# Optimization experiments

Hardware: AMD Instinct MI355X
Metric: run time of the kernel (lower is better)

The kernel has to match this reference:

```python
"""Two-layer hybrid decoder trunk (interleaved token mixers, post-norm DeepNorm, adaLN conditioning).

Layer i uses token mixer (i mod 2): 0 -> forgetting attention (FoX), 1 -> sliding-window GQA with
learned attention sinks and partial rotary. Every token mixer is followed by a gated ConvFFN channel
mixer. Every sub-layer is x <- LayerNorm(alpha * x + (1 + gate) * F(x * (1 + scale) + shift)), where
(shift, scale, gate) come from the per-sequence conditioning vector c.

Inputs:  x (BATCH, SEQ, D_MODEL) f32, c (BATCH, D_MODEL) f32, positions (BATCH, SEQ) int32, weights.
Output:  (BATCH, SEQ, D_MODEL).
"""
import jax, jax.numpy as jnp
from jax import lax

D_MODEL = 2048
BATCH = 8
SEQ = 2048
DEPTH = 2

N_MIXERS = 2
N_FOX = (DEPTH + 1) // 2
N_SWA = DEPTH // 2
Q_BLOCK = 128

FOX_HEADS = 16
FOX_HEAD_DIM = D_MODEL // FOX_HEADS
FOX_WIDTH = FOX_HEADS * FOX_HEAD_DIM

SWA_HEAD_DIM = 64
SWA_Q_HEADS = D_MODEL // SWA_HEAD_DIM
SWA_KV_HEADS = SWA_Q_HEADS // 8
SWA_GROUP = SWA_Q_HEADS // SWA_KV_HEADS
SWA_WINDOW = 128
ROPE_THETA = 500000.0
ROPE_DIM = SWA_HEAD_DIM // 4

D_FF = 5632
CONV_WIDTH = 3

DEEPNORM_ALPHA = (2.0 * DEPTH) ** 0.25
DEEPNORM_BETA = (8.0 * DEPTH) ** -0.25
LN_EPS = 1e-5
ADA_SCALE = 0.2
MAX_POS_OFFSET = 4096


def layer_norm(x, g, b):
    xf = x.astype(jnp.float32)
    mu = jnp.mean(xf, axis=-1, keepdims=True)
    var = jnp.mean(jnp.square(xf - mu), axis=-1, keepdims=True)
    y = (xf - mu) * lax.rsqrt(var + LN_EPS)
    return (y * g.astype(jnp.float32) + b.astype(jnp.float32)).astype(x.dtype)


def rope_partial(t, pos):
    inv_freq = ROPE_THETA ** (-jnp.arange(0, ROPE_DIM, 2, dtype=jnp.float32) / ROPE_DIM)
    ang = pos.astype(jnp.float32)[..., None] * inv_freq
    cos = jnp.cos(ang)[:, :, None, :]
    sin = jnp.sin(ang)[:, :, None, :]
    tr = t[..., :ROPE_DIM].astype(jnp.float32)
    t1, t2 = tr[..., :ROPE_DIM // 2], tr[..., ROPE_DIM // 2:]
    rot = jnp.concatenate([t1 * cos - t2 * sin, t2 * cos + t1 * sin], axis=-1)
    return jnp.concatenate([rot.astype(t.dtype), t[..., ROPE_DIM:]], axis=-1)


def fox_attention(h, w_in, b_f, w_o):
    """Forgetting attention: softmax(q k^T / sqrt(d) + C_t - C_s) v, C = cumsum log sigmoid(forget logits)."""
    B, S, _ = h.shape
    H, dh = FOX_HEADS, FOX_HEAD_DIM
    proj = h @ w_in
    q = proj[..., :FOX_WIDTH].reshape(B, S, H, dh)
    k = proj[..., FOX_WIDTH:2 * FOX_WIDTH].reshape(B, S, H, dh)
    v = proj[..., 2 * FOX_WIDTH:3 * FOX_WIDTH].reshape(B, S, H, dh)
    f_logit = proj[..., 3 * FOX_WIDTH:] + b_f
    log_f = jax.nn.log_sigmoid(f_logit.astype(jnp.float32))
    cum = jnp.cumsum(log_f, axis=1).transpose(0, 2, 1)
    nb = S // Q_BLOCK
    q_blocks = q.reshape(B, nb, Q_BLOCK, H, dh).transpose(1, 0, 2, 3, 4)
    cq_blocks = cum.reshape(B, H, nb, Q_BLOCK).transpose(2, 0, 1, 3)
    key_pos = jnp.arange(S)
    scale = FOX_HEAD_DIM ** -0.5

    def one_block(args):
        qb, cqb, bi = args
        s = jnp.einsum('bqhd,bkhd->bhqk', qb, k).astype(jnp.float32) * scale
        s = s + cqb[..., None] - cum[:, :, None, :]
        q_pos = bi * Q_BLOCK + jnp.arange(Q_BLOCK)
        causal = key_pos[None, :] <= q_pos[:, None]
        s = jnp.where(causal, s, -jnp.inf)
        p = jax.nn.softmax(s, axis=-1).astype(v.dtype)
        return jnp.einsum('bhqk,bkhd->bqhd', p, v)

    o = lax.map(one_block, (q_blocks, cq_blocks, jnp.arange(nb)))
    o = o.transpose(1, 0, 2, 3, 4).reshape(B, S, FOX_WIDTH)
    return o @ w_o


def swa_attention(h, pos, w_in, sinks, w_o):
    """Causal sliding-window GQA (window 128) with per-head sink logits, banded 128-blocks."""
    B, S, _ = h.shape
    Hq, Hk, G, dh = SWA_Q_HEADS, SWA_KV_HEADS, SWA_GROUP, SWA_HEAD_DIM
    proj = h @ w_in
    q = proj[..., :Hq * dh].reshape(B, S, Hq, dh)
    k = proj[..., Hq * dh:(Hq + Hk) * dh].reshape(B, S, Hk, dh)
    v = proj[..., (Hq + Hk) * dh:].reshape(B, S, Hk, dh)
    q = rope_partial(q, pos)
    k = rope_partial(k, pos)
    nb = S // Q_BLOCK
    qb = q.reshape(B, nb, Q_BLOCK, Hk, G, dh)

    def band(t):
        tb = t.reshape(B, nb, Q_BLOCK, Hk, dh)
        prev = jnp.concatenate([jnp.zeros_like(tb[:, :1]), tb[:, :-1]], axis=1)
        return jnp.concatenate([prev, tb], axis=2)

    kb, vb = band(k), band(v)
    s = jnp.einsum('bnqhgd,bnkhd->bnhgqk', qb, kb).astype(jnp.float32) * (dh ** -0.5)
    qi = jnp.arange(Q_BLOCK)[:, None]
    kj = jnp.arange(2 * Q_BLOCK)[None, :]
    rel = qi + Q_BLOCK - kj
    key_abs = (jnp.arange(nb) * Q_BLOCK)[:, None] - Q_BLOCK + kj
    mask = (rel >= 0)[None] & (rel < SWA_WINDOW)[None] & (key_abs[:, None, :] >= 0)
    s = jnp.where(mask[None, :, None, None], s, -jnp.inf)
    sink = jnp.broadcast_to(sinks.astype(jnp.float32).reshape(1, 1, Hk, G, 1, 1), s.shape[:-1] + (1,))
    p = jax.nn.softmax(jnp.concatenate([s, sink], axis=-1), axis=-1)[..., :-1].astype(v.dtype)
    o = jnp.einsum('bnhgqk,bnkhd->bnqhgd', p, vb).reshape(B, S, Hq * dh)
    return o @ w_o


def conv_ffn(h, w_up, conv_w, conv_b, w_down):
    """Gated MLP with causal depthwise conv (width 3) between up-projection and SiLU gate."""
    S = h.shape[1]
    u = h @ w_up
    up = jnp.pad(u, ((0, 0), (CONV_WIDTH - 1, 0), (0, 0)))
    u = sum(up[:, j:j + S] * conv_w[j] for j in range(CONV_WIDTH)) + conv_b
    g, val = u[..., :D_FF], u[..., D_FF:]
    return (jax.nn.silu(g) * val) @ w_down


def setup_inputs(seed: int = 0) -> dict:
    key = jax.random.key(seed)
    ks = jax.random.split(key, 20)
    f32 = jnp.float32
    n = lambda k, shape, s: (jax.random.normal(k, shape, f32) * s)
    D = D_MODEL
    x = n(ks[0], (BATCH, SEQ, D), 1.0)
    c = n(ks[1], (BATCH, D), 1.0)
    offset = jax.random.randint(ks[2], (BATCH, 1), 0, MAX_POS_OFFSET, dtype=jnp.int32)
    positions = (offset + jnp.arange(SEQ, dtype=jnp.int32)[None, :]).astype(jnp.int32)
    fox_w_in = n(ks[3], (N_FOX, D, 3 * FOX_WIDTH + FOX_HEADS), D ** -0.5)
    fox_b_f = n(ks[4], (N_FOX, FOX_HEADS), 0.1)
    fox_w_o = n(ks[5], (N_FOX, FOX_WIDTH, D), FOX_WIDTH ** -0.5 * DEEPNORM_BETA)
    swa_w_in = n(ks[6], (N_SWA, D, (SWA_Q_HEADS + 2 * SWA_KV_HEADS) * SWA_HEAD_DIM), D ** -0.5)
    swa_sinks = n(ks[7], (N_SWA, SWA_Q_HEADS), 0.5)
    swa_w_o = n(ks[8], (N_SWA, SWA_Q_HEADS * SWA_HEAD_DIM, D), (SWA_Q_HEADS * SWA_HEAD_DIM) ** -0.5 * DEEPNORM_BETA)
    ada_w = n(ks[9], (DEPTH, D, 6 * D), ADA_SCALE * D ** -0.5)
    ada_b = n(ks[10], (DEPTH, 6 * D), 0.02)
    ffn_w_up = n(ks[11], (DEPTH, D, 2 * D_FF), D ** -0.5)
    ffn_conv_w = n(ks[12], (DEPTH, CONV_WIDTH, 2 * D_FF), CONV_WIDTH ** -0.5)
    ffn_conv_b = n(ks[13], (DEPTH, 2 * D_FF), 0.02)
    ffn_w_down = n(ks[14], (DEPTH, D_FF, D), D_FF ** -0.5 * DEEPNORM_BETA)
    ln_mix_g = 1.0 + n(ks[15], (DEPTH, D), 0.02)
    ln_mix_b = n(ks[16], (DEPTH, D), 0.02)
    ln_ffn_g = 1.0 + n(ks[17], (DEPTH, D), 0.02)
    ln_ffn_b = n(ks[18], (DEPTH, D), 0.02)
    return {"x": x, "c": c, "positions": positions,
            "fox_w_in": fox_w_in, "fox_b_f": fox_b_f, "fox_w_o": fox_w_o,
            "swa_w_in": swa_w_in, "swa_sinks": swa_sinks, "swa_w_o": swa_w_o,
            "ada_w": ada_w, "ada_b": ada_b,
            "ffn_w_up": ffn_w_up, "ffn_conv_w": ffn_conv_w, "ffn_conv_b": ffn_conv_b, "ffn_w_down": ffn_w_down,
            "ln_mix_g": ln_mix_g, "ln_mix_b": ln_mix_b, "ln_ffn_g": ln_ffn_g, "ln_ffn_b": ln_ffn_b}


def reference(x, c, positions, fox_w_in, fox_b_f, fox_w_o, swa_w_in, swa_sinks, swa_w_o,
              ada_w, ada_b, ffn_w_up, ffn_conv_w, ffn_conv_b, ffn_w_down,
              ln_mix_g, ln_mix_b, ln_ffn_g, ln_ffn_b):
    c_act = jax.nn.silu(c)
    for i in range(DEPTH):
        mod = c_act @ ada_w[i] + ada_b[i]
        sh1, sc1, g1, sh2, sc2, g2 = jnp.split(mod[:, None, :], 6, axis=-1)
        h = x * (1.0 + sc1) + sh1
        j = i // N_MIXERS
        if i % N_MIXERS == 0:
            y = fox_attention(h, fox_w_in[j], fox_b_f[j], fox_w_o[j])
        else:
            y = swa_attention(h, positions, swa_w_in[j], swa_sinks[j], swa_w_o[j])
        x = layer_norm(DEEPNORM_ALPHA * x + (1.0 + g1) * y, ln_mix_g[i], ln_mix_b[i])
        h = x * (1.0 + sc2) + sh2
        y = conv_ffn(h, ffn_w_up[i], ffn_conv_w[i], ffn_conv_b[i], ffn_w_down[i])
        x = layer_norm(DEEPNORM_ALPHA * x + (1.0 + g2) * y, ln_ffn_g[i], ln_ffn_b[i])
    return x
```

## Files before the change

### kernel.hip

```cpp
#include <hip/hip_runtime.h>
#include <hip/hip_cooperative_groups.h>
#include <cstdio>
#include <cstdint>
#include <cmath>
namespace cg = cooperative_groups;
typedef __attribute__((address_space(3))) unsigned long long* ptab_t;
__device__ __forceinline__ const void* ldp(ptab_t ptab, int i) { const unsigned long long v = ptab[i];
    const unsigned lo = __builtin_amdgcn_readfirstlane((unsigned)v), hi = __builtin_amdgcn_readfirstlane((unsigned)(v >> 32)); return (const void*)(const __attribute__((address_space(1))) void*)(((unsigned long long)hi << 32) | lo); }
constexpr size_t WSO_MOD = (size_t)1 << 20, WSO_STATS = ((size_t)1 << 20) + 786432, WSO_Z = (size_t)264 << 20, WSO_UBUF = (size_t)4 << 20, WSO_Q = (size_t)392 << 20;
__device__ __forceinline__ int opaque_tid() { int t = threadIdx.x; asm volatile("" : "+v"(t)); return t & 511; }
namespace pg8 {
#define PG8_LAS __attribute__((address_space(3)))
typedef unsigned short bf16_t;
typedef short bf16x8 __attribute__((ext_vector_type(8)));
typedef float f32x4 __attribute__((ext_vector_type(4)));
typedef unsigned u32x4 __attribute__((ext_vector_type(4)));
typedef unsigned u32x2 __attribute__((ext_vector_type(2)));
constexpr int BM = 256, BK = 64, HALF = 128, HTB = HALF * BK * 2  , STAGE_BYTES = 8 * HTB, NXCD = 8, WGM = 8;

__host__ __device__ __forceinline__ int lds_byte(int r, int c) { const int st = (r >> 4) * 2 + (c >> 5), rr = r & 15, cc = c & 31, ob = rr * 64 + cc * 2; return st * 1024 + (ob ^ (((ob >> 9) & 1) << 5)); }
__host__ __device__ __forceinline__ void stage_rc(int b, int& R, int& C) { const int st = b / 1024, sb = b % 1024, swz = sb ^ (((sb >> 9) & 1) << 5); R = (st >> 1) * 16 + swz / 64; C = (st & 1) * 32 + (swz % 64) / 2; }
__host__ __device__ __forceinline__ int perm32(int rho) { const int n = rho >> 4, i = rho & 15; return 8 * (i >> 2) + 4 * n + (i & 3); }

struct Unit { int pm, pn; };
// ... 468 lines not shown
#undef MASKT
#undef SEAM_K0
#undef HALF_STEP
}
#undef ROW
#undef VMW
#undef VMWN
#undef SLOAD_H
#undef SWRITE_HK
#undef SWRITE_HV
#undef SWRITE_H
}
namespace swa {
typedef unsigned short bf16;
typedef short bf16x8 __attribute__((ext_vector_type(8)));
typedef short s16x4 __attribute__((ext_vector_type(4)));
typedef float f32x16 __attribute__((ext_vector_type(16)));
typedef float f32x4 __attribute__((ext_vector_type(4)));
typedef unsigned u32x4 __attribute__((ext_vector_type(4)));
#define SLAS __attribute__((address_space(3)))
using fox::cvtpk;
constexpr int QKVP = 2560, OP = 2048, KROW = 144;
constexpr int LDS_K = 0, LDS_V = 256 * KROW, LDS_WS = LDS_V + 256 * 64 * 2, LDS_BYTES = LDS_WS + 8 * 256;
__device__ __forceinline__ int v_st2(int k, int c) { const int kk = (k & ~0xC) | ((k & 4) << 1) | ((k & 8) >> 1); return ((kk >> 3) * 2 + (c >> 5)) * 512 + ((kk & 7) * 32 + (c & 31)) * 2; }
__device__ __forceinline__ float bf_lo(unsigned w) { return __uint_as_float(w << 16); }
__device__ __forceinline__ float bf_hi(unsigned w) { return __uint_as_float(w & 0xffff0000u); }
__device__ __forceinline__ u32x4 rope8(u32x4 own, u32x4 oth, const float* tab, bool second) {
    const f32x4 c0 = *(const f32x4*)(tab), c1 = *(const f32x4*)(tab + 4), s0 = *(const f32x4*)(tab + 8), s1 = *(const f32x4*)(tab + 12);
    const float sg = second ? 1.f : -1.f;
    float cs[8] = {c0[0], c0[1], c0[2], c0[3], c1[0], c1[1], c1[2], c1[3]}, sn[8] = {s0[0], s0[1], s0[2], s0[3], s1[0], s1[1], s1[2], s1[3]};
    u32x4 r;
#pragma unroll
    for (int i = 0; i < 4; ++i) { const float a0 = bf_lo(own[i]), a1 = bf_hi(own[i]), b0 = bf_lo(oth[i]), b1 = bf_hi(oth[i]);
        const float o0 = a0 * cs[2 * i] + sg * b0 * sn[2 * i], o1 = a1 * cs[2 * i + 1] + sg * b1 * sn[2 * i + 1];
        r[i] = fox::cvtpk(o0, o1); }
    return r;
}
__device__ __forceinline__ void unit(int b, int n, int hk, const bf16* QKV, bf16* O, const float* rope, const float* sinks, char* lds) {
    const int tid = opaque_tid(), wid = __builtin_amdgcn_readfirstlane(tid >> 6), lane = tid & 63, r32 = lane & 31, hi = lane >> 5;
    const bf16* base = QKV + (size_t)(b * 2048) * QKVP;
    SLAS char* l3 = (SLAS char*)lds;
#pragma unroll
    for (int i = 0; i < 4; ++i) { const int row = i * 64 + (tid >> 3), c = tid & 7, s = 128 * (n - 1) + row; const bool valid = s >= 0;
        u32x4 kv = {0u, 0u, 0u, 0u}, vv = {0u, 0u, 0u, 0u};
        if (valid) { kv = *(const u32x4*)(base + (size_t)s * QKVP + 2048 + hk * 64 + 8 * c); vv = *(const u32x4*)(base + (size_t)s * QKVP + 2304 + hk * 64 + 8 * c); }
        u32x4 ot; ot[0] = __shfl_xor(kv[0], 1); ot[1] = __shfl_xor(kv[1], 1); ot[2] = __shfl_xor(kv[2], 1); ot[3] = __shfl_xor(kv[3], 1);
        if (c < 2 && valid) kv = rope8(kv, ot, rope + (size_t)(b * 2048 + s) * 16, c == 1);
        *(SLAS u32x4*)(l3 + LDS_K + row * KROW + c * 16) = kv;
        *(SLAS u32x4*)(l3 + LDS_V + v_st2(row, 8 * c)) = vv; }
    __syncthreads();
    const int hq = hk * 8 + wid;
    const float sinkL = sinks[hq] * 1.4426950408889634f;
    constexpr float C2 = 0.125f * 1.4426950408889634f;
    const int vb0 = LDS_V + fox::v_rd_base(lane);
    SLAS float* li_l = (SLAS float*)(l3 + LDS_WS + wid * 256);
    for (int c4 = 0; c4 < 4; ++c4) {
        const int qrow = b * 2048 + 128 * n + 32 * c4 + r32;
        bf16x8 qr[4];
#pragma unroll
        for (int ks = 0; ks < 4; ++ks) qr[ks] = *(const bf16x8*)(base + (size_t)(128 * n + 32 * c4 + r32) * QKVP + hq * 64 + 16 * ks + 8 * hi);
        { u32x4 own = __builtin_bit_cast(u32x4, qr[0]); u32x4 ot; ot[0] = __shfl_xor(own[0], 32); ot[1] = __shfl_xor(own[1], 32); ot[2] = __shfl_xor(own[2], 32); ot[3] = __shfl_xor(own[3], 32);
          own = rope8(own, ot, rope + (size_t)qrow * 16, hi == 1); qr[0] = __builtin_bit_cast(bf16x8, own); }
        f32x16 p[5];
#pragma unroll
        for (int jb = 0; jb < 5; ++jb) { p[jb] = f32x16{};
            const SLAS char* kp = l3 + LDS_K + (32 * c4 + 32 * jb + r32) * KROW + hi * 16;
#pragma unroll
            for (int ks = 0; ks < 4; ++ks) { const bf16x8 a = *(const SLAS bf16x8*)(kp + ks * 32); p[jb] = __builtin_amdgcn_mfma_f32_32x32x16_bf16(a, qr[ks], p[jb], 0, 0, 0); } }
        float mx = sinkL;
#pragma unroll
        for (int jb = 0; jb < 5; ++jb) { const bool dead = (n == 0) && (c4 + jb < 4);
#pragma unroll
            for (int r = 0; r < 16; ++r) { const int rel = r32 + 128 - 32 * jb - fox::crow(r, hi); const bool ok = ((unsigned)rel < 128u) && !dead;
                const float t = ok ? p[jb][r] * C2 : -__builtin_inff(); p[jb][r] = t; mx = fmaxf(mx, t); } }
        { auto rr = __builtin_amdgcn_permlane32_swap(__float_as_uint(mx), __float_as_uint(mx), false, false); mx = fmaxf(__uint_as_float(rr[0]), __uint_as_float(rr[1])); }
        float ps = 0.f;
#pragma unroll
        for (int jb = 0; jb < 5; ++jb)
#pragma unroll
            for (int r = 0; r < 16; ++r) { const float e = __builtin_amdgcn_exp2f(p[jb][r] - mx); p[jb][r] = e; ps += e; }
        { auto rr = __builtin_amdgcn_permlane32_swap(__float_as_uint(ps), __float_as_uint(ps), false, false); ps = __uint_as_float(rr[0]) + __uint_as_float(rr[1]); }
        ps += __builtin_amdgcn_exp2f(sinkL - mx);
        f32x16 o[2]; o[0] = f32x16{}; o[1] = f32x16{};
#pragma unroll
        for (int jb = 0; jb < 5; ++jb) { bf16x8 pa0, pa1; PK4(p[jb], 0, pa0); PK4(p[jb], 8, pa1);
            const SLAS char* vp = l3 + vb0 + (2 * c4 + 2 * jb) * 2048;
#pragma unroll
            for (int d0 = 0; d0 < 2; ++d0) {
                const s16x4 l0 = __builtin_bit_cast(s16x4, __builtin_amdgcn_ds_read_tr16_b64_v4i16((SLAS s16x4*)(vp + d0 * 512)));
                const s16x4 h0 = __builtin_bit_cast(s16x4, __builtin_amdgcn_ds_read_tr16_b64_v4i16((SLAS s16x4*)(vp + d0 * 512 + 1024)));
                const s16x4 l1 = __builtin_bit_cast(s16x4, __builtin_amdgcn_ds_read_tr16_b64_v4i16((SLAS s16x4*)(vp + d0 * 512 + 2048)));
                const s16x4 h1 = __builtin_bit_cast(s16x4, __builtin_amdgcn_ds_read_tr16_b64_v4i16((SLAS s16x4*)(vp + d0 * 512 + 3072)));
                o[d0] = __builtin_amdgcn_mfma_f32_32x32x16_bf16(pa0, (bf16x8){l0[0], l0[1], l0[2], l0[3], h0[0], h0[1], h0[2], h0[3]}, o[d0], 0, 0, 0);
                o[d0] = __builtin_amdgcn_mfma_f32_32x32x16_bf16(pa1, (bf16x8){l1[0], l1[1], l1[2], l1[3], h1[0], h1[1], h1[2], h1[3]}, o[d0], 0, 0, 0); } }
        if (hi == 0) li_l[r32] = ps;
        asm volatile("s_waitcnt lgkmcnt(0)" ::: "memory");
        bf16* Ow = O + (size_t)(b * 2048 + 128 * n + 32 * c4) * OP + hq * 64;
#pragma unroll
        for (int r = 0; r < 16; ++r) { const int orow = fox::crow(r, hi); const float rl = __builtin_amdgcn_rcpf(li_l[orow]);
#pragma unroll
            for (int d0 = 0; d0 < 2; ++d0) { const float v = o[d0][r] * rl; const float vn = __shfl_xor(v, 1);
                if ((r32 & 1) == 0) *(unsigned*)(Ow + (size_t)orow * OP + d0 * 32 + r32) = fox::cvtpk(v, vn); } }
        asm volatile("s_waitcnt lgkmcnt(0)" ::: "memory");
    }
    __syncthreads();
}
}
#define LAS __attribute__((address_space(3)))
typedef unsigned short bf16_t;
typedef float f32x4 __attribute__((ext_vector_type(4)));
typedef unsigned u32x4 __attribute__((ext_vector_type(4)));
typedef unsigned u32x2 __attribute__((ext_vector_type(2)));
typedef short bf16x8 __attribute__((ext_vector_type(8)));
constexpr int M = 16384, DM = 2048, SEQ = 2048, NB = 8, DFF = 5632, NFIN = 6160, NSIN = 2560;
constexpr float LN_EPS = 1e-5f, ALPHA = 1.4142135623730951f;
constexpr size_t MiB = 1u << 20;
constexpr size_t WS_MOD = 1 * MiB;
constexpr size_t WS_STATS = 1 * MiB + 786432;
constexpr size_t WS_ROPE = 2 * MiB;
constexpr size_t WS_LOGF = 3 * MiB;
constexpr size_t WS_UBUF = 4 * MiB;
constexpr size_t WS_WFIN = 16 * MiB;
constexpr size_t WS_WFO = 42 * MiB;
constexpr size_t WS_WSIN = 50 * MiB;
constexpr size_t WS_WSO = 60 * MiB;
constexpr size_t WS_WUP = 68 * MiB;
constexpr size_t WS_WDN = 156 * MiB;
constexpr size_t WS_H = 200 * MiB;
constexpr size_t WS_Z = 264 * MiB;
constexpr size_t WS_Q = 392 * MiB;
constexpr size_t WS_K = 456 * MiB, WS_V = 520 * MiB;
constexpr size_t WS_O = 584 * MiB;
constexpr size_t WS_END = 648 * MiB;
static_assert(WSO_MOD == WS_MOD && WSO_STATS == WS_STATS && WSO_Z == WS_Z && WSO_UBUF == WS_UBUF && WSO_Q == WS_Q, "ws map");
constexpr int LDS_HALO = 131072, LDS_PTAB = 139264, LDS_XB = 139264 + 512, LDS_BYTES = 147456;

__device__ __forceinline__ unsigned pk2(float lo, float hi) { return pg8::cvt_pk_bf16(lo, hi); }
__device__ __forceinline__ float wave_sum(float v) {
#pragma unroll
    for (int o = 1; o < 64; o <<= 1) v += __shfl_xor(v, o);
    return v;
}
__device__ __forceinline__ int perm_up(int n) { const int half = n >= DFF ? 1 : 0, ch = n - half * DFF; return (ch >> 7) * 256 + half * 128 + (ch & 127); }
template <int MODE> __device__ __forceinline__ void tr_item(const float* W, int K, int N, bf16_t* WT, LAS float* scr, int item, int lane) {
    const int nblk = (N + 31) / 32, kb = item / nblk, nb = item % nblk, k0 = 64 * kb, n0 = 32 * nb;
    const int nn = n0 + (lane & 31); const bool ok = nn < N;
#pragma unroll 8
    for (int i = 0; i < 32; ++i) { const int kk = 2 * i + (lane >> 5); scr[kk * 33 + (lane & 31)] = ok ? W[(size_t)(k0 + kk) * N + nn] : 0.f; }
    asm volatile("s_waitcnt lgkmcnt(0)" ::: "memory");
    const int c = lane & 7;
#pragma unroll
    for (int j = 0; j < 4; ++j) { const int n = (lane >> 3) + 8 * j; const LAS float* s = scr + (8 * c) * 33 + n;
        u32x4 o; o.x = pk2(s[0 * 33], s[1 * 33]); o.y = pk2(s[2 * 33], s[3 * 33]); o.z = pk2(s[4 * 33], s[5 * 33]); o.w = pk2(s[6 * 33], s[7 * 33]);
        const int ng = n0 + n; if (ng < N) { const int dr = MODE == 1 ? perm_up(ng) : ng; *(u32x4*)(WT + (size_t)dr * K + k0 + 8 * c) = o; } }
    asm volatile("s_waitcnt lgkmcnt(0)" ::: "memory");
}
__device__ __forceinline__ float log_sigmoid(float x) { return fminf(x, 0.f) - log1pf(expf(-fabsf(x))); }

#define XB_TMO      128
#define XB_XCNT(j)  (256  + 64 * (j))
#define XB_XSUB(j)  (1280 + 64 * (j))
#define XB_XGEN(j)  (2304 + 64 * (j))
#define XB_TOP      3328
#define XB_TOPGEN   3392
#define XCD_BAR_WORDS 3456
#define XB_SPIN_CAP (1u << 18)

__device__ __forceinline__ unsigned xb_ld(unsigned* p)              { return __hip_atomic_load(p, __ATOMIC_RELAXED, __HIP_MEMORY_SCOPE_AGENT); }
__device__ __forceinline__ unsigned xb_add(unsigned* p, unsigned v) { return __hip_atomic_fetch_add(p, v, __ATOMIC_RELAXED, __HIP_MEMORY_SCOPE_AGENT); }
__device__ __forceinline__ unsigned xb_xcc_id() { return (unsigned)__builtin_amdgcn_s_getreg((3 << 11) | 20) & 0xFu; }
#define XB_SPIN(cond, bar) do { unsigned _sp = 0; while (cond) { __builtin_amdgcn_s_sleep(1); \
    if ((++_sp & 255u) == 0u) { if (xb_ld(&(bar)[XB_TMO])) break; if (_sp > XB_SPIN_CAP) { atomicAdd(&(bar)[XB_TMO], 1u); break; } } } } while (0)

struct XcdBarrier {
    unsigned* bar; unsigned x;
    volatile LAS unsigned* st;
};

__device__ __forceinline__ XcdBarrier xcd_barrier_post(unsigned* bar, volatile LAS unsigned* st) {
    XcdBarrier b; b.bar = bar; b.x = xb_xcc_id(); b.st = st;
    if (threadIdx.x == 0) (void)xb_add(&bar[XB_XCNT(b.x)], 1u);
    return b;
}
__device__ __forceinline__ void xcd_barrier_complete(unsigned* bar, unsigned x, unsigned& nloc, unsigned& nx) {
    const unsigned G = gridDim.x * gridDim.y * gridDim.z;
    unsigned sum, cnt, mine, sp = 0u;
    for (;;) {
        sum = 0u; cnt = 0u; mine = 0u;
#pragma unroll
        for (unsigned j = 0; j < 16; ++j) { const unsigned c = xb_ld(&bar[XB_XCNT(j)]); sum += c; cnt += (c > 0u) ? 1u : 0u; mine = (j == x) ? c : mine; }
        if (sum == G) break;
        __builtin_amdgcn_s_sleep(1);
        if ((++sp & 255u) == 0u) { if (xb_ld(&bar[XB_TMO])) break; if (sp > XB_SPIN_CAP) { atomicAdd(&bar[XB_TMO], 1u); break; } }
    }
    nloc = mine > 0u ? mine : 1u; nx = cnt > 0u ? cnt : 1u;
}

__device__ __forceinline__ void xcd_barrier(const XcdBarrier& b) {
    asm volatile("s_waitcnt vmcnt(0)" ::: "memory");
    __syncthreads();
    if (threadIdx.x == 0) {
        unsigned* bar = b.bar;
        __builtin_amdgcn_s_waitcnt(0);
        unsigned nloc = b.st[0], nx = b.st[1];
        if (nloc == 0u) { xcd_barrier_complete(bar, b.x, nloc, nx); b.st[0] = nloc; b.st[1] = nx; }
        const unsigned old = xb_add(&bar[XB_XSUB(b.x)], 1u);
        const unsigned gen = old / nloc;
        if (old + 1u == (gen + 1u) * nloc) {
            __builtin_amdgcn_fence(__ATOMIC_RELEASE, "agent");
            asm volatile("s_waitcnt vmcnt(0)" ::: "memory");
            const unsigned og = xb_add(&bar[XB_TOP], 1u);
            const unsigned tg = og / nx;
            if (og + 1u == (tg + 1u) * nx) xb_add(&bar[XB_TOPGEN], 1u);
            else XB_SPIN(xb_ld(&bar[XB_TOPGEN]) == tg, bar);
            __builtin_amdgcn_fence(__ATOMIC_ACQUIRE, "agent");
            xb_add(&bar[XB_XGEN(b.x)], 1u);
            asm volatile("s_waitcnt vmcnt(0)" ::: "memory");
        } else {
            XB_SPIN(xb_ld(&bar[XB_XGEN(b.x)]) == gen, bar);
            __builtin_amdgcn_fence(__ATOMIC_ACQUIRE, "agent");
            asm volatile("s_waitcnt vmcnt(0)" ::: "memory");
        }
    }
    __syncthreads();
}

#ifndef DUPMASK
#define DUPMASK 0
#endif
#define DUP(k) for (int rep_ = 0; rep_ < 1 + ((DUPMASK >> (k)) & 1); ++rep_)
#ifndef PH
#define PH 0xFFFF
#endif
#define ON(k) ((PH >> (k)) & 1)
struct Args { const void* in[19]; float* out; unsigned char* ws; };


__global__ void __launch_bounds__(512, 2) fwd_kernel(Args a) {
    extern __shared__ __attribute__((aligned(16))) unsigned char lds[];
    cg::grid_group grid = cg::this_grid();
#define tid (opaque_tid())
#define lane (opaque_tid() & 63)
#define wid (__builtin_amdgcn_readfirstlane(opaque_tid() >> 6))
    constexpr int G = 256, NGW = G * 8;
#define bid ((int)blockIdx.x)
#define vcu ((bid % 8) * (G / 8) + bid / 8)
#define gw (bid * 8 + wid)
    ptab_t ptab = (ptab_t)(lds + LDS_PTAB);
    if (tid < 19) ptab[tid] = (unsigned long long)a.in[tid];
    if (tid == 19) ptab[19] = (unsigned long long)a.out;
    if (tid == 20) ptab[20] = (unsigned long long)a.ws;
    if (tid == 21) { ((LAS unsigned*)(lds + LDS_XB))[0] = 0u; ((LAS unsigned*)(lds + LDS_XB))[1] = 0u; }
    __syncthreads();
    (void)xcd_barrier_post((unsigned*)a.ws, (volatile LAS unsigned*)(lds + LDS_XB));
    if (a.out == nullptr) grid.sync();
#define GBAR() do { XcdBarrier b_; b_.bar = (unsigned*)WSP; b_.x = xb_xcc_id(); b_.st = (volatile LAS unsigned*)(lds + LDS_XB); xcd_barrier(b_); } while (0)
#define LDP(i) ldp(ptab, (i))
#define x_in ((const float*)LDP(0))
#define c_in ((const float*)LDP(1))
#define pos_in ((const int*)LDP(2))
#define fox_w_in ((const float*)LDP(3))
#define fox_b_f ((const float*)LDP(4))
#define fox_w_o ((const float*)LDP(5))
#define swa_w_in ((const float*)LDP(6))
#define swa_sinks ((const float*)LDP(7))
#define swa_w_o ((const float*)LDP(8))
#define ada_w ((const float*)LDP(9))
#define ada_b ((const float*)LDP(10))
#define ffn_w_up ((const float*)LDP(11))
#define ffn_conv_w ((const float*)LDP(12))
#define ffn_conv_b ((const float*)LDP(13))
#define ffn_w_down ((const float*)LDP(14))
#define ln_mix_g ((const float*)LDP(15))
#define ln_mix_b ((const float*)LDP(16))
#define ln_ffn_g ((const float*)LDP(17))
#define ln_ffn_b ((const float*)LDP(18))
#define xcur ((float*)LDP(19))
#define WSP ((unsigned char*)LDP(20))
#define mod ((float*)(WSP + WS_MOD))
#define rope ((float*)(WSP + WS_ROPE))
#define stats_ ((float*)(WSP + WS_STATS))
#define logf_ ((float*)(WSP + WS_LOGF))
#define ubuf ((float*)(WSP + WS_UBUF))
#define Wfin ((bf16_t*)(WSP + WS_WFIN))
#define Wfo ((bf16_t*)(WSP + WS_WFO))
#define Wsin ((bf16_t*)(WSP + WS_WSIN))
#define Wso ((bf16_t*)(WSP + WS_WSO))
#define Wup ((bf16_t*)(WSP + WS_WUP))
#define Wdn ((bf16_t*)(WSP + WS_WDN))
#define Hb ((bf16_t*)(WSP + WS_H))
#define Zb ((float*)(WSP + WS_Z))
#define Qb ((bf16_t*)(WSP + WS_Q))
#define Kb ((bf16_t*)(WSP + WS_K))
#define Vb ((bf16_t*)(WSP + WS_V))
#define Ob ((bf16_t*)(WSP + WS_O))
#define Actb Qb

    DUP(0) {
    __syncthreads();
    if (ON(0)) {
        const int i = bid * 512 + tid;
        float* rope_ = rope; const int* pos_ = pos_in;
        if (i < M * 8) { const int m = i >> 3, f = i & 7; const float inv = (float)pow(500000.0, -(double)f / 8.0); const float ang = (float)pos_[m] * inv;
            rope_[m * 16 + f] = (float)cos((double)ang); rope_[m * 16 + 8 + f] = (float)sin((double)ang); }
    }
    if (ON(1) && bid < 192) {
        LAS float* sc = (LAS float*)lds; LAS float* red = (LAS float*)(lds + 65536);
        const float* cin_ = c_in; const float* adaw_ = ada_w; const float* adab_ = ada_b; float* mod_ = mod;
        for (int i = tid; i < NB * DM; i += 512) { const int b = i >> 11, k = i & 2047; const float v = cin_[i]; sc[k * 8 + b] = v / (1.f + expf(-v)); }
        __syncthreads();
        const int l = bid / 96, n0 = (bid % 96) * 128, kq = tid >> 5, cl = tid & 31;
        const float* W = adaw_ + (size_t)l * DM * 12288 + n0 + 4 * cl;
        f32x4 acc[8];
#pragma unroll
        for (int b = 0; b < 8; ++b) acc[b] = (f32x4){0.f, 0.f, 0.f, 0.f};
#pragma unroll 4
        for (int kk = 0; kk < 128; ++kk) { const int k = kq + 16 * kk; const f32x4 w = *(const f32x4*)(W + (size_t)k * 12288);
            const f32x4 s0 = *(const LAS f32x4*)(sc + k * 8), s1 = *(const LAS f32x4*)(sc + k * 8 + 4);
            acc[0] += w * s0[0]; acc[1] += w * s0[1]; acc[2] += w * s0[2]; acc[3] += w * s0[3]; acc[4] += w * s1[0]; acc[5] += w * s1[1]; acc[6] += w * s1[2]; acc[7] += w * s1[3]; }
#pragma unroll
        for (int b = 0; b < 8; ++b) *(LAS f32x4*)(red + (kq * 8 + b) * 128 + 4 * cl) = acc[b];
        __syncthreads();
        for (int o = tid; o < 1024; o += 512) { const int b = o >> 7, col = o & 127; float s = 0.f;
#pragma unroll
            for (int q = 0; q < 16; ++q) s += red[(q * 8 + b) * 128 + col];
            mod_[(size_t)(l * 8 + b) * 12288 + n0 + col] = s + adab_[l * 12288 + n0 + col]; }
        __syncthreads();
    }
    if (ON(2)) {
        LAS float* scr = (LAS float*)(lds + wid * 16384);
        const float* p_fin = fox_w_in; const float* p_fo = fox_w_o; const float* p_sin = swa_w_in; const float* p_so = swa_w_o; const float* p_up = ffn_w_up; const float* p_dn = ffn_w_down; unsigned char* wsl = WSP;
        constexpr int I_FIN = 32 * 193, I_SQ = 32 * 64, I_SIN = 32 * 80, I_UP = 32 * 352, I_DN = 88 * 64;
        constexpr int NITEMS = I_FIN + 2 * I_SQ + I_SIN + 2 * I_UP + 2 * I_DN;
        for (int it = gw; it < NITEMS; it += NGW) {
            int r = it;
            if (r < I_FIN) { tr_item<0>(p_fin, DM, NFIN, (bf16_t*)(wsl + WS_WFIN), scr, r, lane); continue; } r -= I_FIN;
            if (r < I_SQ) { tr_item<0>(p_fo, DM, DM, (bf16_t*)(wsl + WS_WFO), scr, r, lane); continue; } r -= I_SQ;
            if (r < I_SIN) { tr_item<0>(p_sin, DM, NSIN, (bf16_t*)(wsl + WS_WSIN), scr, r, lane); continue; } r -= I_SIN;
            if (r < I_SQ) { tr_item<0>(p_so, DM, DM, (bf16_t*)(wsl + WS_WSO), scr, r, lane); continue; } r -= I_SQ;
            if (r < 2 * I_UP) { const int l = r / I_UP; tr_item<1>(p_up + (size_t)l * DM * 2 * DFF, DM, 2 * DFF, (bf16_t*)(wsl + WS_WUP) + (size_t)l * 2 * DFF * DM, scr, r - l * I_UP, lane); continue; } r -= 2 * I_UP;
            { const int l = r / I_DN; tr_item<0>(p_dn + (size_t)l * DFF * DM, DFF, DM, (bf16_t*)(wsl + WS_WDN) + (size_t)l * DM * DFF, scr, r - l * I_DN, lane); }
        }
    }
    }
    GBAR();

    for (int l = 0; l < 2; ++l) {
#define modl (mod + (size_t)l * 8 * 12288)
        if (ON(3) && l == 0) {
            const float* xin_ = x_in; const float* mod0_ = modl; bf16_t* hb_ = Hb; const int ln_ = lane;
            for (int m = gw * 2; m < M; m += NGW * 2) { const float* sh = mod0_ + (size_t)(m >> 11) * 12288; const float* scv = sh + 2048;
                const f32x4* xr = (const f32x4*)(xin_ + (size_t)m * DM) + ln_; u32x2* ho = (u32x2*)(hb_ + (size_t)m * DM) + ln_; f32x4 v[2][8];
#pragma unroll
                for (int q = 0; q < 2; ++q)
#pragma unroll
                    for (int j = 0; j < 8; ++j) v[q][j] = xr[q * (DM / 4) + 64 * j];
#pragma unroll
                for (int j = 0; j < 8; ++j) { const f32x4 sv = *((const f32x4*)scv + ln_ + 64 * j) + 1.0f, tv = *((const f32x4*)sh + ln_ + 64 * j);
#pragma unroll
                    for (int q = 0; q < 2; ++q) { const f32x4 h = v[q][j] * sv + tv; u32x2 w; w.x = pk2(h[0], h[1]); w.y = pk2(h[2], h[3]); ho[q * (DM / 4) + 64 * j] = w; } } }
            GBAR();
        }
        if (l == 0) {
            if (ON(4) && wid < 4) { const int m0 = (bid * 4 + wid) * 16; const bf16_t* hb_ = Hb; const bf16_t* wf_ = Wfin; const float* bfp_ = fox_b_f; float* lfo_ = logf_;
                if (m0 < M) { const bf16_t* ap = hb_ + (size_t)(m0 + (lane & 15)) * DM + 8 * (lane >> 4); const bf16_t* bp = wf_ + (size_t)(6144 + (lane & 15)) * DM + 8 * (lane >> 4);
                    f32x4 c0 = {0.f, 0.f, 0.f, 0.f}, c1 = c0, c2 = c0, c3 = c0;
#pragma unroll 2
                    for (int kk = 0; kk < 64; kk += 4) {
                        c0 = __builtin_amdgcn_mfma_f32_16x16x32_bf16(*(const bf16x8*)(ap + kk * 32), *(const bf16x8*)(bp + kk * 32), c0, 0, 0, 0);
                        c1 = __builtin_amdgcn_mfma_f32_16x16x32_bf16(*(const bf16x8*)(ap + kk * 32 + 32), *(const bf16x8*)(bp + kk * 32 + 32), c1, 0, 0, 0);
                        c2 = __builtin_amdgcn_mfma_f32_16x16x32_bf16(*(const bf16x8*)(ap + kk * 32 + 64), *(const bf16x8*)(bp + kk * 32 + 64), c2, 0, 0, 0);
                        c3 = __builtin_amdgcn_mfma_f32_16x16x32_bf16(*(const bf16x8*)(ap + kk * 32 + 96), *(const bf16x8*)(bp + kk * 32 + 96), c3, 0, 0, 0); }
                    const f32x4 cs = (c0 + c1) + (c2 + c3); const float bf = bfp_[lane & 15];
#pragma unroll
                    for (int r = 0; r < 4; ++r) lfo_[(size_t)(m0 + (lane >> 4) * 4 + r) * 16 + (lane & 15)] = log_sigmoid(cs[r] + bf); } }
            DUP(8) if (ON(5)) { pg8::Gemm g{Hb, Wfin, M, 6144, DM}; pg8::StaticOrder S; S.init(M, 6144, G, bid);
              pg8::EpiBf16 E{ptab, DM, DM, (size_t)(WS_K - WS_Q) / 2};
              pg8::gemm_phase<pg8::EpiBf16, pg8::StaticOrder, true, true>((LAS unsigned char*)lds, g, S, E); }
            GBAR();
            DUP(2) if (ON(6)) {
                fox::Seam S;
                auto mk = [](int j, int vcu_, const bf16_t* Q, const bf16_t* K, const bf16_t* V, bf16_t* O, const float* lf) {
                    const int item = vcu_ + 256 * (j >> 1), bh = item >> 2, xq = item & 3, qb = (j & 1) ? 7 - xq : xq, b = bh >> 4, h = bh & 15;
                    fox::BlockRef r; const size_t ro = (size_t)(b * SEQ) * DM + h * 128;
                    r.Q = Q + ro + (size_t)(qb * 256) * DM; r.K = K + ro; r.V = V + ro; r.O = O + ro + (size_t)(qb * 256) * DM; r.lf = lf + (size_t)(b * SEQ) * 16 + h; r.P0 = qb * 256; return r; };
                { const float* lfp_ = logf_;
                  for (int j = 0; j < 4; ++j) { const fox::BlockRef r = mk(j, vcu, nullptr, nullptr, nullptr, nullptr, lfp_); fox::key_bias(r, (char*)lds, j); } }
                int vc2 = vcu; asm volatile("" : "+s"(vc2));
                const bf16_t* q_ = Qb; const bf16_t* k_ = Kb; const bf16_t* v_ = Vb; bf16_t* o_ = Ob;
                fox::BlockRef cur = mk(0, vc2, q_, k_, v_, o_, nullptr);
                fox::prime(cur, (char*)lds, S);
                for (int j = 0; j < 4; ++j) { const fox::BlockRef nxt = (j < 3) ? mk(j + 1, vc2, q_, k_, v_, o_, nullptr) : cur;
                    fox::block(cur, nxt, (char*)lds, S, j); cur = nxt; }
            }
            GBAR();
        } else {
            if (ON(7)) { pg8::Gemm g{Hb, Wsin, M, NSIN, DM}; pg8::StaticOrder S; S.init(M, NSIN, G, bid);
              pg8::EpiBf16 E{ptab, NSIN, 0, 0};
              pg8::gemm_phase<pg8::EpiBf16, pg8::StaticOrder, true, true>((LAS unsigned char*)lds, g, S, E); }
            GBAR();
            DUP(4) if (ON(8)) { const bf16_t* qkv_ = Qb; bf16_t* o_ = Ob; const float* rp_ = rope; const float* sk_ = swa_sinks;
              for (int u = vcu; u < 512; u += G) { const int hk = u & 3, n = (u >> 2) & 15, b = u >> 6; swa::unit(b, n, hk, qkv_, o_, rp_, sk_, (char*)lds); } }
            GBAR();
        }
        DUP(6) if (ON(9)) { pg8::Gemm g{Ob, l == 0 ? Wfo : Wso, M, DM, DM}; pg8::StaticOrder S; S.init(M, DM, G, bid);
          pg8::EpiZ E{ptab, l, 0};
          pg8::gemm_phase<pg8::EpiZ, pg8::StaticOrder, true, true>((LAS unsigned char*)lds, g, S, E); }
        GBAR();
#define LN_PHASE(GV, BV, SHV, SCV, WRITE_H, WRITE_X) do { const float* zb_ = Zb; float* xc_ = xcur; bf16_t* hb_ = Hb; float* st_ = stats_; const float* gv_ = (GV); const float* bv_ = (BV); const float* shv_ = (SHV); const float* scv_ = (SCV); \
        const int ln_ = lane; \
        for (int m = gw * 2; m < M; m += NGW * 2) { const f32x4* zr = (const f32x4*)(zb_ + (size_t)m * DM) + ln_; f32x4 v[2][8]; float s[2] = {0.f, 0.f}; \
            _Pragma("unroll") for (int q = 0; q < 2; ++q) _Pragma("unroll") for (int j = 0; j < 8; ++j) v[q][j] = zr[q * (DM / 4) + 64 * j]; \
            _Pragma("unroll") for (int q = 0; q < 2; ++q) _Pragma("unroll") for (int j = 0; j < 8; ++j) s[q] += (v[q][j][0] + v[q][j][1]) + (v[q][j][2] + v[q][j][3]); \
            float mean[2], rstd[2]; \
            _Pragma("unroll") for (int q = 0; q < 2; ++q) { mean[q] = wave_sum(s[q]) * (1.f / DM); float s2 = 0.f; \
                _Pragma("unroll") for (int j = 0; j < 8; ++j) { v[q][j] = v[q][j] - mean[q]; s2 += (v[q][j][0] * v[q][j][0] + v[q][j][1] * v[q][j][1]) + (v[q][j][2] * v[q][j][2] + v[q][j][3] * v[q][j][3]); } \
                rstd[q] = 1.f / sqrtf(wave_sum(s2) * (1.f / DM) + LN_EPS); } \
            if (ln_ < 2) { st_[2 * (m + ln_)] = ln_ ? mean[1] : mean[0]; st_[2 * (m + ln_) + 1] = ln_ ? rstd[1] : rstd[0]; } \
            const float* shp = shv_ + (size_t)(m >> 11) * 12288; const float* scp = scv_ + (size_t)(m >> 11) * 12288; \
            _Pragma("unroll") for (int j = 0; j < 8; ++j) { const f32x4 gg = *((const f32x4*)gv_ + ln_ + 64 * j), bb = *((const f32x4*)bv_ + ln_ + 64 * j); \
                f32x4 sv, tv; if (WRITE_H) { sv = *((const f32x4*)scp + ln_ + 64 * j) + 1.0f; tv = *((const f32x4*)shp + ln_ + 64 * j); } \
                _Pragma("unroll") for (int q = 0; q < 2; ++q) { const f32x4 y = v[q][j] * rstd[q] * gg + bb; \
                    if (WRITE_X) ((f32x4*)(xc_ + (size_t)(m + q) * DM) + ln_)[64 * j] = y; \
                    if (WRITE_H) { const f32x4 h = y * sv + tv; u32x2 w; w.x = pk2(h[0], h[1]); w.y = pk2(h[2], h[3]); ((u32x2*)(hb_ + (size_t)(m + q) * DM) + ln_)[64 * j] = w; } } } } } while (0)
        DUP(1) if (ON(10)) LN_PHASE(ln_mix_g + l * DM, ln_mix_b + l * DM, modl + 3 * 2048, modl + 4 * 2048, true, false);
        GBAR();
        DUP(3) if (ON(11)) { pg8::Gemm g{Hb, Wup + (size_t)l * 2 * DFF * DM, M, 2 * DFF, DM}; pg8::StaticOrder S; S.init(M, 2 * DFF, G, bid);
          pg8::EpiUp E{ptab, l, (LAS unsigned char*)lds + LDS_HALO};
          pg8::gemm_phase<pg8::EpiUp, pg8::StaticOrder, true, true>((LAS unsigned char*)lds, g, S, E); }
        GBAR();
        if (ON(12)) {
            const float* cw = ffn_conv_w + (size_t)l * 3 * 2 * DFF; const float* cb = ffn_conv_b + (size_t)l * 2 * DFF; const float* ub_ = ubuf; bf16_t* act_ = Actb;
            for (int i = bid * 512 + tid; i < 64 * 2 * (DFF / 4); i += G * 512) { const int pm = i / (2 * (DFF / 4)), rem = i % (2 * (DFF / 4)), r = rem / (DFF / 4), c4 = (rem % (DFF / 4)) * 4;
                if ((pm & 7) == 0) continue;
                f32x4 y[2];
#pragma unroll
                for (int hf = 0; hf < 2; ++hf) { const float* up = ub_ + ((size_t)((pm - 1) * 4) * 2 + hf) * DFF + c4; const float* uc = ub_ + ((size_t)(pm * 4) * 2 + hf) * DFF + c4;
                    const f32x4 um2 = *(const f32x4*)(up + (size_t)2 * 2 * DFF), um1 = *(const f32x4*)(up + (size_t)3 * 2 * DFF), u0 = *(const f32x4*)(uc), u1 = *(const f32x4*)(uc + (size_t)2 * DFF);
                    const int ci = hf * DFF + c4; const f32x4 w0 = *(const f32x4*)(cw + ci), w1 = *(const f32x4*)(cw + 2 * DFF + ci), w2 = *(const f32x4*)(cw + 4 * DFF + ci), b4 = *(const f32x4*)(cb + ci);
                    y[hf] = (r == 0) ? (w0 * um2 + w1 * um1 + w2 * u0 + b4) : (w0 * um1 + w1 * u0 + w2 * u1 + b4); }
                float o[4];
#pragma unroll
                for (int e = 0; e < 4; ++e) { const float gq = y[0][e]; o[e] = gq / (1.f + expf(-gq)) * y[1][e]; }
                u32x2 w; w.x = pk2(o[0], o[1]); w.y = pk2(o[2], o[3]); *(u32x2*)(act_ + (size_t)(pm * 256 + r) * DFF + c4) = w; }
        }
        GBAR();
        DUP(7) if (ON(13)) { pg8::Gemm g{Actb, Wdn + (size_t)l * DM * DFF, M, DM, DFF}; pg8::StaticOrder S; S.init(M, DM, G, bid);
          pg8::EpiZ E{ptab, l, 1};
          pg8::gemm_phase<pg8::EpiZ, pg8::StaticOrder, true, true>((LAS unsigned char*)lds, g, S, E); }
        GBAR();
        DUP(1) if (!ON(14)) {} else if (l == 0) { LN_PHASE(ln_ffn_g, ln_ffn_b, mod + (size_t)8 * 12288, mod + (size_t)8 * 12288 + 2048, true, false); GBAR(); }
        else { LN_PHASE(ln_ffn_g + DM, ln_ffn_b + DM, mod, mod, false, true); }
    }
}

extern "C" void kernel_launch(void* const* d_in, const int* in_sizes, int n_in, void* d_out, int out_size, void* d_ws, size_t ws_size, hipStream_t stream) {
    static int grid = 0;
    if (grid == 0) {
        if (n_in != 19 || out_size != M * DM || ws_size < WS_END) { fprintf(stderr, "kernel_launch: unexpected shapes (n_in %d out %d ws %zu)\n", n_in, out_size, ws_size); grid = -1; return; }
        int dev = 0, cus = 0, per_cu = 0;
        (void)hipGetDevice(&dev); (void)hipDeviceGetAttribute(&cus, hipDeviceAttributeMultiprocessorCount, dev);
        if (hipFuncSetAttribute((const void*)fwd_kernel, hipFuncAttributeMaxDynamicSharedMemorySize, LDS_BYTES) != hipSuccess) { fprintf(stderr, "kernel_launch: hipFuncSetAttribute failed\n"); grid = -1; return; }
        if (hipOccupancyMaxActiveBlocksPerMultiprocessor(&per_cu, (const void*)fwd_kernel, 512, LDS_BYTES) != hipSuccess || per_cu < 1) { fprintf(stderr, "kernel_launch: occupancy query says %d\n", per_cu); per_cu = 1; }
        (void)hipGetLastError();
        if (cus != 256) fprintf(stderr, "kernel_launch: %d CUs (built for 256)\n", cus);
        grid = 256;
    }
    if (grid < 0) return;
    if (hipMemsetAsync(d_ws, 0, 16384, stream) != hipSuccess) { fprintf(stderr, "kernel_launch: memset failed\n"); return; }
    Args a{};
    for (int i = 0; i < 19; ++i) a.in[i] = d_in[i];
    a.out = (float*)d_out; a.ws = (unsigned char*)d_ws;
    void* params[] = {&a};
    const hipError_t e = hipLaunchCooperativeKernel((const void*)fwd_kernel, dim3(grid), dim3(512), params, LDS_BYTES, stream);
    if (e != hipSuccess) fprintf(stderr, "kernel_launch: cooperative launch failed: %s\n", hipGetErrorString(e));
}
```

Baseline: 3.657 ms.

## Widen weight-transpose tiles to 64x64 with static+dynamic work distribution

Weight conversion to transposed bf16 now processes 64x64 tiles using vectorized f32x4 global loads instead of 32-column scalar loads. Work is split into a static share per wave, sized differently for waves that also run the ada-mod GEMV, plus a dynamic atomic work queue for the remainder. Rope table generation replaces double-precision pow/cos/sin with hardcoded inverse frequencies and float sincosf, and the ada GEMV unroll is raised. Risks include more LDS per wave and register pressure, reliance on an atomic counter at a fixed workspace offset that must be zeroed each call, and slightly different rope precision.

```diff
diff --git a/kernel.hip b/kernel.hip
--- a/kernel.hip
+++ b/kernel.hip
@@ -644,6 +644,23 @@
 #pragma unroll
     for (int j = 0; j < 4; ++j) { const int n = (lane >> 3) + 8 * j; const LAS float* s = scr + (8 * c) * 33 + n;
         u32x4 o; o.x = pk2(s[0 * 33], s[1 * 33]); o.y = pk2(s[2 * 33], s[3 * 33]); o.z = pk2(s[4 * 33], s[5 * 33]); o.w = pk2(s[6 * 33], s[7 * 33]);
+        const int ng = n0 + n; if (ng < N) { const int dr = MODE == 1 ? perm_up(ng) : ng; *(u32x4*)(WT + (size_t)dr * K + k0 + 8 * c) = o; } }
+    asm volatile("s_waitcnt lgkmcnt(0)" ::: "memory");
+}
+template <int MODE> __device__ __forceinline__ void tr64_item(const float* W, int K, int N, bf16_t* WT, LAS float* scr, int item, int lane) {
+    const int nblk = (N + 63) / 64, kb = item / nblk, nb = item % nblk, k0 = 64 * kb, n0 = 64 * nb;
+    const int kr = lane >> 4, c4 = (lane & 15) * 4, nn = n0 + c4; const bool ok = nn < N;
+    f32x4 v[16];
+    const float* wp = W + (size_t)(k0 + kr) * N + nn;
+#pragma unroll
+    for (int i = 0; i < 16; ++i) v[i] = ok ? *(const f32x4*)(wp + (size_t)(4 * i) * N) : (f32x4){0.f, 0.f, 0.f, 0.f};
+#pragma unroll
+    for (int i = 0; i < 16; ++i) { LAS float* d = scr + (4 * i + kr) * 65 + c4; d[0] = v[i][0]; d[1] = v[i][1]; d[2] = v[i][2]; d[3] = v[i][3]; }
+    asm volatile("s_waitcnt lgkmcnt(0)" ::: "memory");
+    const int c = lane & 7;
+#pragma unroll
+    for (int j = 0; j < 8; ++j) { const int n = (lane >> 3) + 8 * j; const LAS float* s = scr + (8 * c) * 65 + n;
+        u32x4 o; o.x = pk2(s[0 * 65], s[1 * 65]); o.y = pk2(s[2 * 65], s[3 * 65]); o.z = pk2(s[4 * 65], s[5 * 65]); o.w = pk2(s[6 * 65], s[7 * 65]);
         const int ng = n0 + n; if (ng < N) { const int dr = MODE == 1 ? perm_up(ng) : ng; *(u32x4*)(WT + (size_t)dr * K + k0 + 8 * c) = o; } }
     asm volatile("s_waitcnt lgkmcnt(0)" ::: "memory");
 }
@@ -793,8 +810,10 @@
     if (ON(0)) {
         const int i = bid * 512 + tid;
         float* rope_ = rope; const int* pos_ = pos_in;
-        if (i < M * 8) { const int m = i >> 3, f = i & 7; const float inv = (float)pow(500000.0, -(double)f / 8.0); const float ang = (float)pos_[m] * inv;
-            rope_[m * 16 + f] = (float)cos((double)ang); rope_[m * 16 + 8 + f] = (float)sin((double)ang); }
+        if (i < M * 8) { const int m = i >> 3, f = i & 7;
+            const float inv = f == 0 ? 1.0f : f == 1 ? 0.1939227432012558f : f == 2 ? 0.03760603070259094f : f == 3 ? 0.007292664609849453f : f == 4 ? 0.0014142135623842478f : f == 5 ? 0.00027424818836152554f : f == 6 ? 5.3182957344688475e-05f : 1.0313385246263351e-05f;
+            const float ang = (float)pos_[m] * inv; float sn, cs; sincosf(ang, &sn, &cs);
+            rope_[m * 16 + f] = cs; rope_[m * 16 + 8 + f] = sn; }
     }
     if (ON(1) && bid < 192) {
         LAS float* sc = (LAS float*)lds; LAS float* red = (LAS float*)(lds + 65536);
@@ -806,7 +825,7 @@
         f32x4 acc[8];
 #pragma unroll
         for (int b = 0; b < 8; ++b) acc[b] = (f32x4){0.f, 0.f, 0.f, 0.f};
-#pragma unroll 4
+#pragma unroll 8
         for (int kk = 0; kk < 128; ++kk) { const int k = kq + 16 * kk; const f32x4 w = *(const f32x4*)(W + (size_t)k * 12288);
             const f32x4 s0 = *(const LAS f32x4*)(sc + k * 8), s1 = *(const LAS f32x4*)(sc + k * 8 + 4);
             acc[0] += w * s0[0]; acc[1] += w * s0[1]; acc[2] += w * s0[2]; acc[3] += w * s0[3]; acc[4] += w * s1[0]; acc[5] += w * s1[1]; acc[6] += w * s1[2]; acc[7] += w * s1[3]; }
@@ -820,18 +839,26 @@
         __syncthreads();
     }
     if (ON(2)) {
-        LAS float* scr = (LAS float*)(lds + wid * 16384);
+        LAS float* scr = (LAS float*)(lds + wid * 16640);
         const float* p_fin = fox_w_in; const float* p_fo = fox_w_o; const float* p_sin = swa_w_in; const float* p_so = swa_w_o; const float* p_up = ffn_w_up; const float* p_dn = ffn_w_down; unsigned char* wsl = WSP;
-        constexpr int I_FIN = 32 * 193, I_SQ = 32 * 64, I_SIN = 32 * 80, I_UP = 32 * 352, I_DN = 88 * 64;
+        constexpr int I_FIN = 32 * 97, I_SQ = 32 * 32, I_SIN = 32 * 40, I_UP = 32 * 176, I_DN = 88 * 32;
         constexpr int NITEMS = I_FIN + 2 * I_SQ + I_SIN + 2 * I_UP + 2 * I_DN;
-        for (int it = gw; it < NITEMS; it += NGW) {
-            int r = it;
-            if (r < I_FIN) { tr_item<0>(p_fin, DM, NFIN, (bf16_t*)(wsl + WS_WFIN), scr, r, lane); continue; } r -= I_FIN;
-            if (r < I_SQ) { tr_item<0>(p_fo, DM, DM, (bf16_t*)(wsl + WS_WFO), scr, r, lane); continue; } r -= I_SQ;
-            if (r < I_SIN) { tr_item<0>(p_sin, DM, NSIN, (bf16_t*)(wsl + WS_WSIN), scr, r, lane); continue; } r -= I_SIN;
-            if (r < I_SQ) { tr_item<0>(p_so, DM, DM, (bf16_t*)(wsl + WS_WSO), scr, r, lane); continue; } r -= I_SQ;
-            if (r < 2 * I_UP) { const int l = r / I_UP; tr_item<1>(p_up + (size_t)l * DM * 2 * DFF, DM, 2 * DFF, (bf16_t*)(wsl + WS_WUP) + (size_t)l * 2 * DFF * DM, scr, r - l * I_UP, lane); continue; } r -= 2 * I_UP;
-            { const int l = r / I_DN; tr_item<0>(p_dn + (size_t)l * DFF * DM, DFF, DM, (bf16_t*)(wsl + WS_WDN) + (size_t)l * DM * DFF, scr, r - l * I_DN, lane); }
+        unsigned* qctr = (unsigned*)(wsl + 15360);
+        const int ln_ = lane;
+        constexpr int NS_ADA = 9, NS_FREE = 14, NSTATIC = 192 * 8 * NS_ADA + 64 * 8 * NS_FREE;
+        static_assert(NSTATIC <= NITEMS, "static share");
+        const int gw_ = gw; const int nst = (bid < 192) ? NS_ADA : NS_FREE; const int sbase = (bid < 192) ? gw_ * NS_ADA : 192 * 8 * NS_ADA + (gw_ - 192 * 8) * NS_FREE;
+        for (int si = 0;; ++si) {
+            int r;
+            if (si < nst) r = sbase + si;
+            else { unsigned itv = 0u; if (ln_ == 0) itv = __hip_atomic_fetch_add(qctr, 1u, __ATOMIC_RELAXED, __HIP_MEMORY_SCOPE_AGENT);
+                   r = NSTATIC + (int)__builtin_amdgcn_readfirstlane(itv); if (r >= NITEMS) break; }
+            if (r < 2 * I_UP) { const int l = r / I_UP; tr64_item<1>(p_up + (size_t)l * DM * 2 * DFF, DM, 2 * DFF, (bf16_t*)(wsl + WS_WUP) + (size_t)l * 2 * DFF * DM, scr, r - l * I_UP, ln_); continue; } r -= 2 * I_UP;
+            if (r < 2 * I_DN) { const int l = r / I_DN; tr64_item<0>(p_dn + (size_t)l * DFF * DM, DFF, DM, (bf16_t*)(wsl + WS_WDN) + (size_t)l * DM * DFF, scr, r - l * I_DN, ln_); continue; } r -= 2 * I_DN;
+            if (r < I_FIN) { tr64_item<0>(p_fin, DM, NFIN, (bf16_t*)(wsl + WS_WFIN), scr, r, ln_); continue; } r -= I_FIN;
+            if (r < I_SQ) { tr64_item<0>(p_fo, DM, DM, (bf16_t*)(wsl + WS_WFO), scr, r, ln_); continue; } r -= I_SQ;
+            if (r < I_SIN) { tr64_item<0>(p_sin, DM, NSIN, (bf16_t*)(wsl + WS_WSIN), scr, r, ln_); continue; } r -= I_SIN;
+            tr64_item<0>(p_so, DM, DM, (bf16_t*)(wsl + WS_WSO), scr, r, ln_);
         }
     }
     }
```

Measured after the change: 3.568 ms. 2.4% less time.
